# Kernel tuning notes

Measured on AMD Instinct MI355X. Metric: run time of the kernel, lower is better.

The kernel has to match this reference:

```python
"""Hybrid decoder block: parallel multi-scale causal pooling mixer and native sparse attention (NSA),
merged by per-channel sigmoid gates (Griffin-style), followed by one output projection.

Inputs: x (BATCH, SEQ, D_MODEL) float32 plus per-layer parameters stacked over DEPTH.
Output: (BATCH, SEQ, D_MODEL) = final RMSNorm of the residual stream.
"""
import jax, jax.numpy as jnp
from jax import lax
import numpy as np

D_MODEL = 2048
BATCH = 1
SEQ = 8192
DEPTH = 1

POOL_WIDTH = D_MODEL // 2
POOL_WINDOWS = (2, 4, 8, 16)
N_POOL_GROUPS = len(POOL_WINDOWS)
POOL_GROUP = POOL_WIDTH // N_POOL_GROUPS
N_Q_HEADS = 16
N_KV_HEADS = 4
GROUP = N_Q_HEADS // N_KV_HEADS
HEAD_DIM = D_MODEL // N_Q_HEADS
NSA_WIDTH = N_Q_HEADS * HEAD_DIM
KV_WIDTH = N_KV_HEADS * HEAD_DIM
CMP_BLOCK = 32
CMP_STRIDE = 16
CMP_HIDDEN = 2 * HEAD_DIM
SEL_BLOCK = 64
N_SEL = 16
WINDOW = 512
Q_BLOCK = 128
ROPE_THETA = 10000.0
EPS = 1e-6
NEG = -1e30
FORCE = 1e6
N_BRANCHES = 2
IN_SPLITS = (POOL_WIDTH, POOL_WIDTH, NSA_WIDTH, KV_WIDTH, KV_WIDTH, KV_WIDTH, KV_WIDTH,
             KV_WIDTH, KV_WIDTH, NSA_WIDTH, 3 * N_Q_HEADS)
D_IN = sum(IN_SPLITS)


def rmsnorm(x, w):
    xf = x.astype(jnp.float32)
    y = xf * lax.rsqrt(jnp.mean(xf * xf, axis=-1, keepdims=True) + EPS)
    return (y * w.astype(jnp.float32)).astype(x.dtype)


def rope(x, pos):
    half = HEAD_DIM // 2
    inv = ROPE_THETA ** (-jnp.arange(half, dtype=jnp.float32) / half)
    ang = pos.astype(jnp.float32)[:, None] * inv[None, :]
    cos = jnp.cos(ang)[None, :, None, :]
    sin = jnp.sin(ang)[None, :, None, :]
    xf = x.astype(jnp.float32)
    x1, x2 = xf[..., :half], xf[..., half:]
    return jnp.concatenate([x1 * cos - x2 * sin, x2 * cos + x1 * sin], axis=-1).astype(x.dtype)


def pool_mixer(u, mix, scale):
    b, s, _ = u.shape
    ug = u.reshape(b, s, N_POOL_GROUPS, POOL_GROUP)
    uf = ug.astype(jnp.float32)
    c = jnp.pad(jnp.cumsum(uf, axis=1), ((0, 0), (1, 0), (0, 0), (0, 0)))
    t = np.arange(s)
    win = np.array(POOL_WINDOWS)
    lo = np.maximum(t[:, None] + 1 - win[None, :], 0)
    cnt = jnp.asarray(np.minimum(t[:, None] + 1, win[None, :]).astype(np.float32))
    c_lo = c[:, lo, np.arange(N_POOL_GROUPS)[None, :]]
    mean = (c[:, 1:] - c_lo) / cnt[None, :, :, None]
    pooled = (mean - uf).astype(u.dtype)
    z = jnp.einsum("bsgc,gcd->bsgd", pooled, mix).reshape(b, s, POOL_WIDTH)
    return z * scale


def compress(kraw, pe, w1, w2):
    s = kraw.shape[1]
    n_cmp = (s - CMP_BLOCK) // CMP_STRIDE + 1
    idx = np.arange(n_cmp)[:, None] * CMP_STRIDE + np.arange(CMP_BLOCK)[None, :]
    kb = kraw[:, idx] + pe[None, None, :, None, :]
    hdn = jax.nn.silu(jnp.einsum("bnlhd,ldf->bnhf", kb, w1))
    return jnp.einsum("bnhf,fe->bnhe", hdn, w2)


def nsa_attention(q, kc, vc, ks, vs, kw, vw, gates):
    b, s = q.shape[0], q.shape[1]
    n_cmp = kc.shape[1]
    n_blk = s // SEL_BLOCK
    n_sel = min(N_SEL, n_blk)
    scale = HEAD_DIM ** -0.5
    cmp_end = jnp.arange(n_cmp) * CMP_STRIDE + CMP_BLOCK - 1
    ratio = SEL_BLOCK // CMP_STRIDE
    sub = CMP_BLOCK // CMP_STRIDE
    sel_idx = (np.arange(n_blk)[:, None, None] * ratio + np.arange(ratio)[None, :, None]
               - np.arange(sub)[None, None, :]).reshape(n_blk, ratio * sub)
    sel_valid = jnp.asarray((sel_idx >= 0) & (sel_idx < n_cmp))
    sel_idx = np.clip(sel_idx, 0, n_cmp - 1)
    ks_blk = ks.reshape(b, n_blk, SEL_BLOCK, N_KV_HEADS, HEAD_DIM).transpose(0, 3, 1, 2, 4)
    vs_blk = vs.reshape(b, n_blk, SEL_BLOCK, N_KV_HEADS, HEAD_DIM).transpose(0, 3, 1, 2, 4)
    kw_pad = jnp.pad(kw, ((0, 0), (WINDOW, 0), (0, 0), (0, 0)))
    vw_pad = jnp.pad(vw, ((0, 0), (WINDOW, 0), (0, 0), (0, 0)))
    gather = jax.vmap(jax.vmap(lambda kt, ix: kt[ix]))
    jblk = jnp.arange(n_blk)

    def block(i):
        s0 = i * Q_BLOCK
        qb = lax.dynamic_slice_in_dim(q, s0, Q_BLOCK, axis=1)
        gb = lax.dynamic_slice_in_dim(gates, s0, Q_BLOCK, axis=1)
        tpos = s0 + jnp.arange(Q_BLOCK)
        sc = jnp.einsum("bqhgd,bnhd->bhgqn", qb, kc, preferred_element_type=jnp.float32) * scale
        cvalid = cmp_end[None, :] <= tpos[:, None]
        p_c = jnp.where(cvalid, jax.nn.softmax(jnp.where(cvalid, sc, NEG), axis=-1), 0.0)
        o_c = jnp.einsum("bhgqn,bnhe->bqhge", p_c.astype(vc.dtype), vc)
        imp_c = p_c.sum(axis=2)
        imp = jnp.where(sel_valid, imp_c[..., sel_idx], 0.0).sum(-1)
        jt = (tpos // SEL_BLOCK)[:, None]
        forced = (jblk[None, :] == 0) | (jblk[None, :] == jt) | (jblk[None, :] == jt - 1)
        imp = jnp.where(forced, FORCE, imp)
        imp = jnp.where(jblk[None, :] > jt, NEG, imp)
        _, top = lax.top_k(imp, n_sel)
        kg = gather(ks_blk, top)
        vg = gather(vs_blk, top)
        kpos = top[..., None] * SEL_BLOCK + jnp.arange(SEL_BLOCK)
        svalid = kpos <= tpos[None, None, :, None, None]
        ss = jnp.einsum("bqhgd,bhqnld->bhgqnl", qb, kg, preferred_element_type=jnp.float32) * scale
        ss = jnp.where(svalid[:, :, None], ss, NEG)
        p_s = jax.nn.softmax(ss.reshape(ss.shape[:4] + (-1,)), axis=-1).reshape(ss.shape)
        o_s = jnp.einsum("bhgqnl,bhqnle->bqhge", p_s.astype(vg.dtype), vg)
        kwb = lax.dynamic_slice_in_dim(kw_pad, s0, WINDOW + Q_BLOCK, axis=1)
        vwb = lax.dynamic_slice_in_dim(vw_pad, s0, WINDOW + Q_BLOCK, axis=1)
        wpos = s0 - WINDOW + jnp.arange(WINDOW + Q_BLOCK)
        diff = tpos[:, None] - wpos[None, :]
        wvalid = (diff >= 0) & (diff < WINDOW) & (wpos[None, :] >= 0)
        sw = jnp.einsum("bqhgd,bkhd->bhgqk", qb, kwb, preferred_element_type=jnp.float32) * scale
        p_w = jax.nn.softmax(jnp.where(wvalid, sw, NEG), axis=-1)
        o_w = jnp.einsum("bhgqk,bkhe->bqhge", p_w.astype(vwb.dtype), vwb)
        return gb[..., 0:1] * o_c + gb[..., 1:2] * o_s + gb[..., 2:3] * o_w

    out = lax.map(block, jnp.arange(s // Q_BLOCK))
    return out.transpose(1, 0, 2, 3, 4, 5).reshape(b, s, NSA_WIDTH)


def setup_inputs(seed: int = 0) -> dict:
    key = jax.random.key(seed)
    ks = jax.random.split(key, 20)
    f32 = jnp.float32
    nrm = lambda k, shape, fan: jax.random.normal(k, shape, f32) * (fan ** -0.5)
    L = DEPTH
    return {
        "x": jax.random.normal(ks[0], (BATCH, SEQ, D_MODEL), f32),
        "norm_w": 1.0 + 0.05 * jax.random.normal(ks[1], (L, D_MODEL), f32),
        "w_in": nrm(ks[2], (L, D_MODEL, D_IN), D_MODEL),
        "pool_mix": nrm(ks[3], (L, N_POOL_GROUPS, POOL_GROUP, POOL_GROUP), POOL_GROUP),
        "pool_scale": 1.0 + 0.1 * jax.random.normal(ks[4], (L, POOL_WIDTH), f32),
        "cmp_pe_k": 0.1 * jax.random.normal(ks[5], (L, CMP_BLOCK, HEAD_DIM), f32),
        "cmp_w1_k": nrm(ks[6], (L, CMP_BLOCK, HEAD_DIM, CMP_HIDDEN), CMP_BLOCK * HEAD_DIM),
        "cmp_w2_k": nrm(ks[7], (L, CMP_HIDDEN, HEAD_DIM), CMP_HIDDEN),
        "cmp_pe_v": 0.1 * jax.random.normal(ks[8], (L, CMP_BLOCK, HEAD_DIM), f32),
        "cmp_w1_v": nrm(ks[9], (L, CMP_BLOCK, HEAD_DIM, CMP_HIDDEN), CMP_BLOCK * HEAD_DIM),
        "cmp_w2_v": nrm(ks[10], (L, CMP_HIDDEN, HEAD_DIM), CMP_HIDDEN),
        "w_pool_out": nrm(ks[11], (L, POOL_WIDTH, D_MODEL), POOL_WIDTH),
        "w_nsa_out": nrm(ks[12], (L, NSA_WIDTH, D_MODEL), NSA_WIDTH),
        "w_merge": nrm(ks[13], (L, D_MODEL, N_BRANCHES * D_MODEL), D_MODEL),
        "b_merge": 0.01 * jax.random.normal(ks[14], (L, N_BRANCHES * D_MODEL), f32),
        "w_out": nrm(ks[15], (L, D_MODEL, D_MODEL), D_MODEL),
        "final_norm_w": 1.0 + 0.05 * jax.random.normal(ks[16], (D_MODEL,), f32),
    }


def reference(x, norm_w, w_in, pool_mix, pool_scale, cmp_pe_k, cmp_w1_k, cmp_w2_k,
              cmp_pe_v, cmp_w1_v, cmp_w2_v, w_pool_out, w_nsa_out, w_merge, b_merge,
              w_out, final_norm_w):
    b, s, _ = x.shape
    pos = jnp.arange(s)
    n_cmp = (s - CMP_BLOCK) // CMP_STRIDE + 1
    cmp_pos = jnp.arange(n_cmp) * CMP_STRIDE + CMP_BLOCK - 1
    split_at = np.cumsum(IN_SPLITS)[:-1].tolist()
    for layer in range(DEPTH):
        h = rmsnorm(x, norm_w[layer])
        proj = h @ w_in[layer]
        (u_pool, g_pool, q, kc_raw, vc_raw, k_sel, v_sel, k_win, v_win,
         g_nsa, g_br) = jnp.split(proj, split_at, axis=-1)
        y_pool = pool_mixer(u_pool, pool_mix[layer], pool_scale[layer]) * jax.nn.silu(g_pool)
        y_a = y_pool @ w_pool_out[layer]
        heads = lambda t, n: t.reshape(b, s, n, HEAD_DIM)
        qh = rope(heads(q, N_Q_HEADS), pos).reshape(b, s, N_KV_HEADS, GROUP, HEAD_DIM)
        kc = rope(compress(heads(kc_raw, N_KV_HEADS), cmp_pe_k[layer], cmp_w1_k[layer],
                           cmp_w2_k[layer]), cmp_pos)
        vc = compress(heads(vc_raw, N_KV_HEADS), cmp_pe_v[layer], cmp_w1_v[layer], cmp_w2_v[layer])
        ksh = rope(heads(k_sel, N_KV_HEADS), pos)
        kwh = rope(heads(k_win, N_KV_HEADS), pos)
        gates = jax.nn.sigmoid(g_br).reshape(b, s, N_KV_HEADS, GROUP, 3)
        o_nsa = nsa_attention(qh, kc, vc, ksh, heads(v_sel, N_KV_HEADS), kwh,
                              heads(v_win, N_KV_HEADS), gates)
        y_b = (o_nsa * jax.nn.silu(g_nsa)) @ w_nsa_out[layer]
        gm = jax.nn.sigmoid(h @ w_merge[layer] + b_merge[layer]).reshape(b, s, N_BRANCHES, D_MODEL)
        merged = gm[:, :, 0] * y_a + gm[:, :, 1] * y_b
        x = x + merged @ w_out[layer]
    return rmsnorm(x, final_norm_w)
```

## Files before the change

kernel.hip:

```cpp
#include <hip/hip_runtime.h>
#include <cstdio>
#include <cstdint>

#define LAS __attribute__((address_space(3)))
#define GAS __attribute__((address_space(1)))
typedef unsigned short bf16_t;
typedef short bf16x8 __attribute__((ext_vector_type(8)));
typedef short s16x4 __attribute__((ext_vector_type(4)));
typedef float f32x4 __attribute__((ext_vector_type(4)));
typedef float f32x16 __attribute__((ext_vector_type(16)));
typedef unsigned u32x4 __attribute__((ext_vector_type(4)));
typedef unsigned u32x2 __attribute__((ext_vector_type(2)));
typedef float f32x2_t __attribute__((ext_vector_type(2)));
typedef __bf16 bf16x2_t __attribute__((ext_vector_type(2)));

#ifndef EXP_QKT2
#define EXP_QKT2 0
#endif
#ifndef DUP_PHASE
#define DUP_PHASE -1
#endif
#ifndef N_LAUNCHES_PER_PHASE
#define N_LAUNCHES_PER_PHASE 0
#endif

constexpr int S = 8192, DM = 2048, NCAT = 13568;
constexpr int HD = 128, NKV = 4, NCMP = 511;
constexpr float EPS = 1e-6f;

constexpr size_t MiB = 1u << 20;
constexpr size_t WS_CTL = 0, CTL_BYTES = 1 * MiB;
constexpr size_t WS_WCAT = 1 * MiB;
constexpr size_t WS_SLAB = WS_WCAT;
constexpr size_t WS_ONSA = WS_WCAT;
constexpr size_t WS_MIXT = 54 * MiB;
constexpr size_t WS_WPOT = 55 * MiB;
constexpr size_t WS_WNOT = 59 * MiB;
constexpr size_t WS_WOT  = 67 * MiB;
constexpr size_t WS_W1KT = 75 * MiB, WS_W1VT = 77 * MiB;
constexpr size_t WS_W2KT = 79 * MiB, WS_W2VT = 79 * MiB + 65536;
constexpr size_t WS_B1P  = 80 * MiB + 262144;
// ... 1 lines not shown
constexpr size_t WS_KC   = 79 * MiB + 262144, WS_VC = 79 * MiB + 786432;
constexpr size_t WS_ROPE = 81 * MiB;
constexpr size_t WS_SSQ  = 85 * MiB;
constexpr size_t WS_H    = 86 * MiB;
constexpr size_t WS_U    = 118 * MiB, WS_GP = 134 * MiB;
constexpr size_t WS_YAG  = WS_U;
constexpr size_t WS_Q    = 150 * MiB;
constexpr size_t WS_KCR  = 182 * MiB, WS_VCR = 190 * MiB, WS_KS = 198 * MiB, WS_VS = 206 * MiB, WS_KW = 214 * MiB, WS_VW = 222 * MiB;
constexpr size_t WS_GN   = 230 * MiB;
constexpr size_t WS_GBR  = 262 * MiB;
constexpr size_t WS_K8S = 198 * MiB, WS_K8W = 202 * MiB;
constexpr size_t WS_V8S = 206 * MiB, WS_V8W = 210 * MiB;
constexpr size_t WS_V8TS = 214 * MiB, WS_V8TW = 218 * MiB;
constexpr size_t WS_ONSA8 = WS_WCAT + 32 * MiB;
constexpr float   ONSA_SCALE = 64.f, WNO_SCALE = 64.f;
constexpr size_t WS_Q8   = 266 * MiB;
constexpr size_t WS_END  = 282 * MiB;
constexpr int CW_BAR = 4096;

constexpr int RING_BYTES = 131072;
constexpr int LDSCTL_OFF = RING_BYTES, MISC_OFF = LDSCTL_OFF + 320;
constexpr int LDS_BYTES = 147456;
constexpr int NWAVES = 8;

#define LDS_WAIT() asm volatile("s_waitcnt lgkmcnt(0)" ::: "memory")
#define VM_WAIT() asm volatile("s_waitcnt vmcnt(0)" ::: "memory")

__device__ __forceinline__ unsigned cvtpk(float lo, float hi) { f32x2_t v = {lo, hi}; bf16x2_t b = __builtin_convertvector(v, bf16x2_t); return __builtin_bit_cast(unsigned, b); }
__device__ __forceinline__ float sat8(float x) { return __builtin_amdgcn_fmed3f(x, -448.f, 448.f); }
__device__ __forceinline__ unsigned cvt4_fp8(float a, float b, float c, float d) { int w = __builtin_amdgcn_cvt_pk_fp8_f32(a, b, 0, false); return (unsigned)__builtin_amdgcn_cvt_pk_fp8_f32(c, d, w, true); }
// ... 88 lines not shown
    __device__ __forceinline__ size_t ka(int t) const { return (size_t)t * (BK * 2); } };
struct AddrCmp { int ntile;
    __device__ __forceinline__ const char* A(const char* b, const Unit& u) const { return b + (size_t)(u.pm >> 3) * (8 * MiB) + (size_t)((u.pm >> 1) & 3) * (2 * MiB) + (size_t)(u.pm & 1) * (256 * 4096) + ka(u.pn * ntile); }
    __device__ __forceinline__ const char* B(const char* b, const Unit& u) const { return b + (size_t)(u.pm >> 3) * (2 * MiB) + (size_t)u.pn * ntile * (BK * 2); }
    __device__ __forceinline__ size_t ka(int t) const { return (size_t)t * (BK * 2); } };
struct StaticOrder {
    int nM, nN, nwg, G, c;
    __host__ __device__ void init(int M, int N, int G_, int c_) { nM = M / BM; nN = N / BM; nwg = nM * nN; G = G_; c = c_; }
    __host__ __device__ bool next(int i, Unit& u) const {
        const long L = (long)i * G + c; if (L >= nwg) return false;
        int wgid = (int)L; { const int q = nwg / NXCD, r = nwg % NXCD, xcd = wgid % NXCD, off = wgid / NXCD; wgid = (xcd < r ? xcd * (q + 1) : r * (q + 1) + (xcd - r) * q) + off; }
        const int nig = WGM * nN, gid = wgid / nig, fm = gid * WGM, gsz = (nM - fm) < WGM ? (nM - fm) : WGM;
        u.pm = fm + ((wgid % nig) % gsz); u.pn = (wgid % nig) / gsz; return true;
    }
};
template <class Epi, bool ALIGN_EPI, class Addr>
__device__ __forceinline__ void gemm_phase(LAS unsigned char* lds, const Gemm g, const StaticOrder& S, const Epi& E, const Addr& AD) {
    const int tid = otid(), wid = __builtin_amdgcn_readfirstlane(tid >> 6), lane = tid & 63, wr = wid >> 2, wc = wid & 3, fr = lane & 15, fq = lane >> 4;
    const int K = g.K, nt = K / BK;
    unsigned voffA[2], voffB[2];
#pragma unroll
    for (int i = 0; i < 2; ++i) { int R, C; stage_rc(tid * 16 + i * 8192, R, C); const int Rb = (R & ~31) + perm32(R & 31);
        voffA[i] = (unsigned)(R * g.lda + C) * 2u; voffB[i] = (unsigned)(Rb * g.ldb + C) * 2u; }
    const size_t kstep = (size_t)(BK * 2);
    const size_t hA = (size_t)HALF * g.lda * 2, hB = (size_t)HALF * g.ldb * 2;
    const unsigned ldsw = (unsigned)wid * 1024u;
    const int aoff = lds_byte(wr * 64 + fr, fq * 8), boff = lds_byte(wc * 32 + fr, fq * 8);
#define PG8_SA(b, h) (((b) * 2 + (h)) * HTB)
#define PG8_SB(b, h) ((4 + (b) * 2 + (h)) * HTB)
#define PG8_STAGE(bufoff, gbase, voff) do { _Pragma("unroll") for (int _i = 0; _i < 2; ++_i) \
        __builtin_amdgcn_global_load_lds((const unsigned*)((const char*)(gbase) + (voff)[_i]), (LAS unsigned*)(lds + (bufoff) + ldsw + _i * 8192), 16, 0, 0); } while (0)
#define PG8_LDA(dst, b, h) do { _Pragma("unroll") for (int m = 0; m < 4; ++m) _Pragma("unroll") for (int k = 0; k < 2; ++k) dst[m][k] = *(const LAS bf16x8*)(lds + PG8_SA(b, h) + aoff + m * 2048 + k * 1024); } while (0)
#define PG8_LDB(dst, b, h) do { _Pragma("unroll") for (int n = 0; n < 2; ++n) _Pragma("unroll") for (int k = 0; k < 2; ++k) dst[n][k] = *(const LAS bf16x8*)(lds + PG8_SB(b, h) + boff + n * 2048 + k * 1024); } while (0)
#define PG8_MMA(ai, bj, At, Bt) do { __builtin_amdgcn_s_setprio(1); _Pragma("unroll") for (int m = 0; m < 4; ++m) _Pragma("unroll") for (int n = 0; n < 2; ++n) _Pragma("unroll") for (int k = 0; k < 2; ++k) \
        acc[ai][bj][m][n] = __builtin_amdgcn_mfma_f32_16x16x32_bf16(Bt[n][k], At[m][k], acc[ai][bj][m][n], 0, 0, 0); __builtin_amdgcn_s_setprio(0); } while (0)
#define PG8_WAIT_V(n) asm volatile("s_waitcnt vmcnt(" #n ")" ::: "memory")
#define PG8_WAIT_L(n) asm volatile("s_waitcnt lgkmcnt(" #n ")" ::: "memory")
#define PG8_BAR __builtin_amdgcn_s_barrier()
#define PG8_SCHED __builtin_amdgcn_sched_barrier(0)
    Unit cur, nxt; int ui = 0;
    if (!S.next(0, cur)) return;
    f32x4 acc[2][2][4][2];
#pragma unroll
    for (int a = 0; a < 2; ++a)
#pragma unroll
        for (int b = 0; b < 2; ++b)
#pragma unroll
            for (int m = 0; m < 4; ++m)
#pragma unroll
                for (int n = 0; n < 2; ++n) acc[a][b][m][n] = (f32x4){0.f, 0.f, 0.f, 0.f};
    bf16x8 At[4][2], B0[2][2], B1[2][2];
    const char* cA = AD.A((const char*)g.A, cur); const char* cB = AD.B((const char*)g.Bt, cur);
    PG8_STAGE(PG8_SB(0, 0), cB, voffB); PG8_STAGE(PG8_SB(0, 1), cB + hB, voffB); PG8_STAGE(PG8_SA(0, 0), cA, voffA); PG8_STAGE(PG8_SA(0, 1), cA + hA, voffA);
    if (wr == 1) PG8_BAR;
    PG8_WAIT_V(2); PG8_BAR;
    PG8_STAGE(PG8_SB(1, 0), cB + kstep, voffB); PG8_STAGE(PG8_SA(1, 0), cA + kstep, voffA); PG8_STAGE(PG8_SB(1, 1), cB + hB + kstep, voffB);
    PG8_WAIT_V(6); PG8_BAR;
    for (;;) {
        const bool has_next = S.next(ui + 1, nxt);
        const char* nA = has_next ? AD.A((const char*)g.A, nxt) : cA; const char* nB = has_next ? AD.B((const char*)g.Bt, nxt) : cB;
        for (int t = 0; t < nt; t += 2) {
            const bool last = (t == nt - 2);
            const char* a1 = cA + AD.ka(t) + kstep;
            const char* a2 = last ? nA : cA + AD.ka(t + 2); const char* b2 = last ? nB : cB + (size_t)(t + 2) * kstep;
            const char* a3 = a2 + kstep; const char* b3 = b2 + kstep;
            PG8_LDB(B0, 0, 0); PG8_LDB(B1, 0, 1); PG8_SCHED; PG8_LDA(At, 0, 0); PG8_STAGE(PG8_SA(1, 1), a1 + hA, voffA);
            PG8_WAIT_V(8); PG8_WAIT_L(0); PG8_BAR; PG8_MMA(0, 0, At, B0); PG8_MMA(0, 1, At, B1); PG8_BAR; PG8_SCHED;
            PG8_LDA(At, 0, 1); PG8_STAGE(PG8_SB(0, 0), b2, voffB); PG8_STAGE(PG8_SB(0, 1), b2 + hB, voffB); PG8_STAGE(PG8_SA(0, 0), a2, voffA);
            PG8_WAIT_V(8); PG8_WAIT_L(0); PG8_BAR; PG8_MMA(1, 0, At, B0); PG8_MMA(1, 1, At, B1); PG8_BAR; PG8_SCHED;
            PG8_LDB(B0, 1, 0); PG8_LDB(B1, 1, 1); PG8_SCHED; PG8_LDA(At, 1, 0); PG8_STAGE(PG8_SA(0, 1), a2 + hA, voffA);
            PG8_WAIT_V(8); PG8_WAIT_L(0); PG8_BAR; PG8_MMA(0, 0, At, B0); PG8_MMA(0, 1, At, B1); PG8_BAR; PG8_SCHED;
            PG8_LDA(At, 1, 1); PG8_STAGE(PG8_SB(1, 0), b3, voffB); PG8_STAGE(PG8_SB(1, 1), b3 + hB, voffB); PG8_STAGE(PG8_SA(1, 0), a3, voffA);
            PG8_WAIT_V(8); PG8_WAIT_L(0); PG8_BAR; PG8_MMA(1, 0, At, B0); PG8_MMA(1, 1, At, B1); PG8_BAR; PG8_SCHED;
        }
        if constexpr (ALIGN_EPI) { if (wr == 0) PG8_BAR; }
        E(acc, cur, wr, wc, fr, fq);
        if (!has_next) break;
#pragma unroll
        for (int a = 0; a < 2; ++a)
#pragma unroll
            for (int b = 0; b < 2; ++b)
#pragma unroll
                for (int m = 0; m < 4; ++m)
#pragma unroll
                    for (int n = 0; n < 2; ++n) acc[a][b][m][n] = (f32x4){0.f, 0.f, 0.f, 0.f};
        cur = nxt; cA = nA; cB = nB; ++ui;
        if constexpr (ALIGN_EPI) { if (wr == 1) PG8_BAR; }
    }
    PG8_WAIT_V(0);
    if constexpr (!ALIGN_EPI) { if (wr == 0) PG8_BAR; }
    PG8_BAR;
#undef PG8_SA
#undef PG8_SB
#undef PG8_STAGE
#undef PG8_LDA
#undef PG8_LDB
#undef PG8_MMA
#undef PG8_WAIT_V
#undef PG8_WAIT_L
#undef PG8_BAR
#undef PG8_SCHED
}
typedef int v8i_g __attribute__((ext_vector_type(8)));
typedef int v4i_g __attribute__((ext_vector_type(4)));
template <class Epi>
__device__ __forceinline__ void gemm_phase2(LAS unsigned char* lds, const Gemm g0, const Gemm g1, const StaticOrder& S, const Epi& E) {
    int tid = otid(); const int wid = __builtin_amdgcn_readfirstlane(tid >> 6), lane = tid & 63, wr = wid >> 2, wc = wid & 3, fr = lane & 15, fq = lane >> 4;
#define PG8_MKOFF(vA, vB, G) do { _Pragma("unroll") for (int i_ = 0; i_ < 2; ++i_) { int R_, C_; stage_rc(tid * 16 + i_ * 8192, R_, C_); const int Rb_ = (R_ & ~31) + perm32(R_ & 31); \
        (vA)[i_] = (unsigned)(R_ * (G).lda + C_) * 2u; (vB)[i_] = (unsigned)(Rb_ * (G).ldb + C_) * 2u; } } while (0)
    const size_t kstep = (size_t)(BK * 2);
    const size_t hA0 = (size_t)HALF * g0.lda * 2, hB0 = (size_t)HALF * g0.ldb * 2, hA1 = hA0, hB1 = hB0;
    unsigned ldsw = (unsigned)wid * 1024u;
    int aoff = lds_byte(wr * 64 + fr, fq * 8), boff = lds_byte(wc * 32 + fr, fq * 8);
#define PG8_SA(b, h) (((b) * 2 + (h)) * HTB)
#define PG8_SB(b, h) ((4 + (b) * 2 + (h)) * HTB)
#define PG8_STAGE(bufoff, gbase, voff) do { _Pragma("unroll") for (int _i = 0; _i < 2; ++_i) \
        __builtin_amdgcn_global_load_lds((const unsigned*)((const char*)(gbase) + (voff)[_i]), (LAS unsigned*)(lds + (bufoff) + ldsw + _i * 8192), 16, 0, 0); } while (0)
#define PG8_LDA(dst, b, h) do { _Pragma("unroll") for (int m = 0; m < 4; ++m) _Pragma("unroll") for (int k = 0; k < 2; ++k) dst[m][k] = *(const LAS bf16x8*)(lds + PG8_SA(b, h) + aoff + m * 2048 + k * 1024); } while (0)
#define PG8_LDB(dst, b, h) do { _Pragma("unroll") for (int n = 0; n < 2; ++n) _Pragma("unroll") for (int k = 0; k < 2; ++k) dst[n][k] = *(const LAS bf16x8*)(lds + PG8_SB(b, h) + boff + n * 2048 + k * 1024); } while (0)
// ... 65 lines not shown
#undef PG8_WAIT_L
#undef PG8_BAR
#undef PG8_SCHED
#undef PG8_MKOFF
#undef PG8_LD8
#undef PG8_LDA8
#undef PG8_LDB8
}
}

typedef f32x4 Acc[2][2][4][2];
__device__ __forceinline__ u32x4 pack8(f32x4 a, f32x4 b) { u32x4 w; w.x = cvtpk(a[0], a[1]); w.y = cvtpk(a[2], a[3]); w.z = cvtpk(b[0], b[1]); w.w = cvtpk(b[2], b[3]); return w; }
__device__ __forceinline__ void unpack8(u32x4 w, f32x4& a, f32x4& b) { a = (f32x4){bflo(w.x), bfhi(w.x), bflo(w.y), bfhi(w.y)}; b = (f32x4){bflo(w.z), bfhi(w.z), bflo(w.w), bfhi(w.w)}; }

struct EpiInProj {
    unsigned char* ws; bf16_t* gm; const float* bmerge;
    __device__ __forceinline__ void operator()(const Acc& acc, const pg8::Unit& u, int wr, int wc, int fr, int fq) const {
        const int pn = u.pn;
        bf16_t* dst; int ldc, cb, mode; size_t bjs = 128; unsigned char* dst8 = nullptr;
        if (pn < 4)       { dst = (bf16_t*)(ws + WS_U);   ldc = 1024; cb = pn * 256;        mode = 0; }
        else if (pn < 8)  { dst = (bf16_t*)(ws + WS_GP);  ldc = 1024; cb = (pn - 4) * 256;  mode = 1; }
        else if (pn < 16) { dst = (bf16_t*)(ws + WS_Q);   ldc = 2048; cb = (pn - 8) * 256;  mode = 3; dst8 = ws + WS_Q8; }
        else if (pn < 28) { const int k = (pn - 16) >> 1; dst = (bf16_t*)(ws + WS_KCR + (size_t)k * (8 * MiB)); ldc = 512; cb = ((pn - 16) & 1) * 256; mode = (k == 2 || k == 4) ? 3 : 0;
                            if (k < 2) { ldc = 128; cb = 0; bjs = (size_t)S * 128; dst += (size_t)((pn - 16) & 1) * 2 * S * 128; }
                            else { dst8 = ws + (k == 2 ? WS_K8S : k == 3 ? WS_V8S : k == 4 ? WS_K8W : WS_V8W); dst = nullptr; } }
        else if (pn < 36) { dst = (bf16_t*)(ws + WS_GN);  ldc = 2048; cb = (pn - 28) * 256; mode = 1; }
        else if (pn < 52) { dst = gm;                     ldc = 4096; cb = (pn - 36) * 256; mode = 2; }
        else              { dst = (bf16_t*)(ws + WS_GBR); ldc = 256;  cb = 0;               mode = 4; }
        const int row0 = u.pm * 256 + wr * 64 + fr, cl = wc * 32 + 8 * fq, col0 = cb + cl;
        const float* rcos = (const float*)(ws + WS_ROPE); const float* rsin = rcos + (size_t)S * 64;
#pragma unroll
        for (int ai = 0; ai < 2; ++ai)
#pragma unroll
            for (int m = 0; m < 4; ++m) {
                const int row = row0 + ai * 128 + m * 16;
                bf16_t* rowp = dst + (size_t)row * ldc + col0;
                f32x4 cs0, cs1, sn0, sn1;
                if (mode == 3) { const int i0 = (cl & 127) >> 1; cs0 = *(const f32x4*)(rcos + (size_t)row * 64 + i0); sn0 = *(const f32x4*)(rsin + (size_t)row * 64 + i0); }
#pragma unroll
                for (int bj = 0; bj < 2; ++bj) {
                    f32x4 v0 = acc[ai][bj][m][0], v1 = acc[ai][bj][m][1];
                    if (mode == 1) { for (int e = 0; e < 4; ++e) { v0[e] = siluf_(v0[e]); v1[e] = siluf_(v1[e]); } }
                    else if (mode == 2 || mode == 4) { if (mode == 2) { v0 = v0 + *(const f32x4*)(bmerge + col0 + bj * 128); v1 = v1 + *(const f32x4*)(bmerge + col0 + bj * 128 + 4); } for (int e = 0; e < 4; ++e) { v0[e] = sigmoidf_(v0[e]); v1[e] = sigmoidf_(v1[e]); } }
                    else if (mode == 3) {
                        f32x4 o0, o1;
                        o0[0] = v0[0] * cs0[0] - v0[1] * sn0[0]; o0[1] = v0[1] * cs0[0] + v0[0] * sn0[0];
                        o0[2] = v0[2] * cs0[1] - v0[3] * sn0[1]; o0[3] = v0[3] * cs0[1] + v0[2] * sn0[1];
                        o1[0] = v1[0] * cs0[2] - v1[1] * sn0[2]; o1[1] = v1[1] * cs0[2] + v1[0] * sn0[2];
                        o1[2] = v1[2] * cs0[3] - v1[3] * sn0[3]; o1[3] = v1[3] * cs0[3] + v1[2] * sn0[3];
                        v0 = o0; v1 = o1;
                    }
                    if (dst) *(u32x4*)(rowp + bj * bjs) = pack8(v0, v1);
                    if (dst8) { u32x2 w8; w8.x = cvt4_fp8(sat8(v0[0]), sat8(v0[1]), sat8(v0[2]), sat8(v0[3])); w8.y = cvt4_fp8(sat8(v1[0]), sat8(v1[1]), sat8(v1[2]), sat8(v1[3])); *(u32x2*)(dst8 + (size_t)row * ldc + col0 + bj * 128) = w8; }
                }
            }
    }
// ... 109 lines not shown
            if (f8scale > 0.f) { u32x2 o8; o8.x = cvt4_fp8(sat8(s[0 * 32] * f8scale), sat8(s[1 * 32] * f8scale), sat8(s[2 * 32] * f8scale), sat8(s[3 * 32] * f8scale)); o8.y = cvt4_fp8(sat8(s[4 * 32] * f8scale), sat8(s[5 * 32] * f8scale), sat8(s[6 * 32] * f8scale), sat8(s[7 * 32] * f8scale));
                *(GAS u32x2*)((unsigned char*)WT + (size_t)(row_off + dr) * ldt + k0 + 8 * c) = o8; }
            else *(GAS u32x4*)(WT + (size_t)(row_off + dr) * ldt + k0 + 8 * c) = o; } }
    LDS_WAIT(); asm volatile("" ::: "memory");
}

__device__ __forceinline__ void p0_prologue(const Frame& F, const Args& a) {
    unsigned char* ws = a.ws;
    LAS float* scr = (LAS float*)(F.lds + F.wave * 8192);
    const int gw = F.vcu * NWAVES + F.wave, NGW = F.G * NWAVES, lane = F.lane;
    constexpr int I_WIN = 32 * 258, I_WM = 32 * 128;
    for (int it = gw; it < I_WIN + I_WM; it += NGW) {
        int r = it;
        if (r < I_WIN) { const int kb = r / 258, nb = 32 + r % 258, n0 = nb * 32;
            const bool perm = (n0 >= 2048 && n0 < 4096) || (n0 >= 5120 && n0 < 5632) || (n0 >= 6144 && n0 < 6656);
            transpose_item(a.in[2], 9264, 9264, (bf16_t*)(ws + WS_WCAT), 2048, nb >= 288 ? 4096 : 0, perm, scr, kb, nb, lane); continue; } r -= I_WIN;
        transpose_item(a.in[13], 4096, 4096, (bf16_t*)(ws + WS_WCAT), 2048, 9216, false, scr, r / 128, r % 128, lane);
    }
    {
        const float* win = a.in[2]; const float* mix = a.in[3]; bf16_t* WC = (bf16_t*)(ws + WS_WCAT); const int r = lane & 31, hh = lane >> 5;
        for (int it = gw; it < 1024; it += NGW) {
            const int g = it >> 8, d0 = ((it >> 5) & 7) * 32, kin0 = (it & 31) * 64;
            f32x16 acc0 = f32x16{}, acc1 = f32x16{};
            const float* ap = mix + (size_t)g * 65536 + (size_t)(8 * hh) * 256 + d0 + r;
            const float* bp0 = win + (size_t)(kin0 + r) * 9264 + g * 256 + 8 * hh; const float* bp1 = bp0 + (size_t)32 * 9264;
#pragma unroll 4
            for (int k = 0; k < 16; ++k) {
                f32x4 a0, a1;
#pragma unroll
                for (int j = 0; j < 4; ++j) { a0[j] = ap[(size_t)(k * 16 + j) * 256]; a1[j] = ap[(size_t)(k * 16 + 4 + j) * 256]; }
                const u32x4 af = pack8(a0, a1), b0 = pack8(*(const f32x4*)(bp0 + k * 16), *(const f32x4*)(bp0 + k * 16 + 4)), b1 = pack8(*(const f32x4*)(bp1 + k * 16), *(const f32x4*)(bp1 + k * 16 + 4));
                acc0 = __builtin_amdgcn_mfma_f32_32x32x16_bf16(__builtin_bit_cast(bf16x8, af), __builtin_bit_cast(bf16x8, b0), acc0, 0, 0, 0);
                acc1 = __builtin_amdgcn_mfma_f32_32x32x16_bf16(__builtin_bit_cast(bf16x8, af), __builtin_bit_cast(bf16x8, b1), acc1, 0, 0, 0);
            }
#pragma unroll
            for (int e = 0; e < 16; ++e) { int ee = e; asm volatile("" : "+v"(ee)); bf16_t* rowp = WC + (size_t)(g * 256 + d0 + crow(ee, hh)) * 2048 + kin0 + r;
                const float v0 = acc0[e], v1 = acc1[e], n0_ = dpp_x1f(v0), n1_ = dpp_x1f(v1);
                if ((r & 1) == 0) { *(unsigned*)rowp = cvtpk(v0, n0_); *(unsigned*)(rowp + 32) = cvtpk(v1, n1_); } }
        }
    }
    for (int i = gw * 64 + lane; i < 53248; i += NGW * 64) *(GAS u32x4*)(ws + WS_WCAT + (size_t)13360 * 4096 + (size_t)i * 16) = (u32x4){0u, 0u, 0u, 0u};
    {
        const float* x = a.in[0]; const float* nw = a.in[1]; bf16_t* H = (bf16_t*)(ws + WS_H);
        f32x4 wv[8];
#pragma unroll
        for (int j = 0; j < 8; ++j) wv[j] = *((const f32x4*)nw + lane + 64 * j);
        for (int m = gw; m < S; m += NGW) {
            const f32x4* xr = (const f32x4*)(x + (size_t)m * DM) + lane; f32x4 v[8]; float s = 0.f;
#pragma unroll
            for (int j = 0; j < 8; ++j) { v[j] = xr[64 * j]; s += (v[j][0] * v[j][0] + v[j][1] * v[j][1]) + (v[j][2] * v[j][2] + v[j][3] * v[j][3]); }
            const float rstd = 1.0f / sqrtf(wave_sum(s) * (1.f / DM) + EPS);
            u32x2* o = (u32x2*)(H + (size_t)m * DM) + lane;
#pragma unroll
            for (int j = 0; j < 8; ++j) { const f32x4 y = v[j] * rstd * wv[j]; u32x2 w; w.x = cvtpk(y[0], y[1]); w.y = cvtpk(y[2], y[3]); o[64 * j] = w; }
        }
    }
    {
        float* rcos = (float*)(ws + WS_ROPE); float* rsin = rcos + (size_t)S * 64;
        for (int e = gw * 64 + lane; e < S * 64; e += NGW * 64) {
            const int pos = e >> 6, i = e & 63;
            double inv = 1.0, b = 0.86596432336006535;
            for (int k = i; k; k >>= 1) { if (k & 1) inv *= b; b *= b; }
            const double t = (double)pos * inv * 0.15915494309189535;
            const float fr = (float)(t - floor(t));
            rcos[e] = __builtin_amdgcn_cosf(fr); rsin[e] = __builtin_amdgcn_sinf(fr);
        }
    }
}
__device__ __forceinline__ void p1_late_weights(const Frame& F, const Args& a, int cw, int NCW) {
// ... 497 lines not shown
    for (int u = F.tid; u < (LDS_BYTES - LDSCTL_OFF) / 4; u += NWAVES * 64) ((LAS unsigned*)(F.lds + LDSCTL_OFF))[u] = 0u;
    __syncthreads();
    XcdBarrier bar; bar.bar = (unsigned*)(ws + WS_CTL) + CW_BAR; bar.x = 0; bar.st = nullptr;
#if !N_LAUNCHES_PER_PHASE
    bar = xcd_barrier_post((unsigned*)(ws + WS_CTL) + CW_BAR, MISC + 8);
#endif
    const int lo = args.ph_lo, hi = args.ph_hi;
#define IN(k) (lo <= (k) && (k) < hi && (F.tid = otid(), F.lane = F.tid & 63, true))
#define SEAM(k) do { if (IN(k) && IN((k) + 1)) xcd_barrier(bar); } while (0)
    bf16_t* const GM = (bf16_t*)args.out;

    for (int rep_ = 0; rep_ < (DUP_PHASE == 0 ? 2 : 1); ++rep_) if (IN(0)) { if (rep_) xcd_barrier(bar); p0_prologue(F, args); } SEAM(0);
    for (int rep_ = 0; rep_ < (DUP_PHASE == 1 ? 2 : 1); ++rep_) if (IN(1)) { if (rep_) xcd_barrier(bar);
        pg8::Gemm g{(const bf16_t*)(ws + WS_H), (const bf16_t*)(ws + WS_WCAT), 2048, 2048, 2048};
        pg8::StaticOrder So; So.init(S, NCAT, F.G, (int)blockIdx.x);
        EpiInProj E{ws, GM, args.in[14]};
        pg8::AddrAffine AD{(size_t)256 * 2048 * 2, (size_t)256 * 2048 * 2};
        pg8::gemm_phase<EpiInProj, true>(F.lds, g, So, E, AD);
        { const int nun = (So.nwg + F.G - 1) / F.G, full = So.nwg - (nun - 1) * F.G;
          const int base = full < F.G ? full : 0; if ((int)blockIdx.x >= base) p1_late_weights(F, args, ((int)blockIdx.x - base) * NWAVES + F.wave, (F.G - base) * NWAVES); }
    } SEAM(1);
    for (int rep_ = 0; rep_ < (DUP_PHASE == 2 ? 2 : 1); ++rep_) if (IN(2)) { if (rep_) xcd_barrier(bar);
        pg8::Gemm g{(const bf16_t*)(ws + WS_KCR), (const bf16_t*)(ws + WS_W1KT), 2048, 4096, 4096 / NSPLIT};
        pg8::StaticOrder So; So.init(16 * 256, NSPLIT * 256, F.G, (int)blockIdx.x);
        EpiSlab E{(float*)(ws + WS_SLAB)};
        pg8::AddrCmp AD{(4096 / NSPLIT) / 64};
        pg8::gemm_phase<EpiSlab, false>(F.lds, g, So, E, AD);
        { const int base = F.G > So.nwg ? So.nwg : 0; if ((int)blockIdx.x >= base) { p2_ypool(F, ws, args.in[4], ((int)blockIdx.x - base) * NWAVES + F.wave, (F.G - base) * NWAVES); p2_vt8(F, ws, ((int)blockIdx.x - base) * NWAVES + F.wave, (F.G - base) * NWAVES); } }
        if (blockIdx.x == F.G - 1) { const float* b1p = (const float*)(ws + WS_B1P); float* b1 = (float*)(ws + WS_B1); const int t = F.tid; float s = 0.f;
            for (int c = 0; c < 64; ++c) s += b1p[((t >> 8) * 64 + c) * 256 + (t & 255)];
            b1[t] = s; }
    } SEAM(2);
    for (int rep_ = 0; rep_ < (DUP_PHASE == 3 ? 2 : 1); ++rep_) if (IN(3)) { if (rep_) xcd_barrier(bar);
// ... 47 lines not shown
```

Before: 997.1 us.

## Split input projection so Q and selected/window K/V columns use FP8 scaled MFMA

The fused input-projection GEMM is split in two. The Q and selected/window K/V output columns (4096 of them) move to a second GEMM pass that uses fp8 operands with v_mfma_scale_f32_16x16x128_f8f6f4. The normed activations are also written as fp8, and those weight columns are transposed into a separate scaled fp8 buffer. The epilogue column mapping is remapped and the accumulators are rescaled by 1/64. This halves operand bandwidth and raises MFMA throughput for those columns, at the cost of lower precision, an extra fp8 activation write, a second GEMM tile schedule with its own tail, and possible accuracy risk from saturating to ±448.

Result: faster. 964.1 us (-3.3%).

```diff
diff --git a/kernel.hip b/kernel.hip
--- a/kernel.hip
+++ b/kernel.hip
@@ -24,7 +24,7 @@
 #define N_LAUNCHES_PER_PHASE 0
 #endif
 
-constexpr int S = 8192, DM = 2048, NCAT = 13568;
+constexpr int S = 8192, DM = 2048, NCAT = 9472;
 constexpr int HD = 128, NKV = 4, NCMP = 511;
 constexpr float EPS = 1e-6f;
 
@@ -56,6 +56,9 @@
 constexpr size_t WS_V8TS = 214 * MiB, WS_V8TW = 218 * MiB;
 constexpr size_t WS_ONSA8 = WS_WCAT + 32 * MiB;
 constexpr float   ONSA_SCALE = 64.f, WNO_SCALE = 64.f;
+constexpr size_t WS_H8   = 214 * MiB;
+constexpr size_t WS_W8   = 38 * MiB;
+constexpr float   W8_SCALE = 64.f;
 constexpr size_t WS_Q8   = 266 * MiB;
 constexpr size_t WS_END  = 282 * MiB;
 constexpr int CW_BAR = 4096;
@@ -174,7 +177,9 @@
         u.pm = fm + ((wgid % nig) % gsz); u.pn = (wgid % nig) / gsz; return true;
     }
 };
-template <class Epi, bool ALIGN_EPI, class Addr>
+typedef int v8i_g __attribute__((ext_vector_type(8)));
+typedef int v4i_g __attribute__((ext_vector_type(4)));
+template <class Epi, bool ALIGN_EPI, class Addr, bool FP8 = false>
 __device__ __forceinline__ void gemm_phase(LAS unsigned char* lds, const Gemm g, const StaticOrder& S, const Epi& E, const Addr& AD) {
     const int tid = otid(), wid = __builtin_amdgcn_readfirstlane(tid >> 6), lane = tid & 63, wr = wid >> 2, wc = wid & 3, fr = lane & 15, fq = lane >> 4;
     const int K = g.K, nt = K / BK;
@@ -192,12 +197,26 @@
         __builtin_amdgcn_global_load_lds((const unsigned*)((const char*)(gbase) + (voff)[_i]), (LAS unsigned*)(lds + (bufoff) + ldsw + _i * 8192), 16, 0, 0); } while (0)
 #define PG8_LDA(dst, b, h) do { _Pragma("unroll") for (int m = 0; m < 4; ++m) _Pragma("unroll") for (int k = 0; k < 2; ++k) dst[m][k] = *(const LAS bf16x8*)(lds + PG8_SA(b, h) + aoff + m * 2048 + k * 1024); } while (0)
 #define PG8_LDB(dst, b, h) do { _Pragma("unroll") for (int n = 0; n < 2; ++n) _Pragma("unroll") for (int k = 0; k < 2; ++k) dst[n][k] = *(const LAS bf16x8*)(lds + PG8_SB(b, h) + boff + n * 2048 + k * 1024); } while (0)
-#define PG8_MMA(ai, bj, At, Bt) do { __builtin_amdgcn_s_setprio(1); _Pragma("unroll") for (int m = 0; m < 4; ++m) _Pragma("unroll") for (int n = 0; n < 2; ++n) _Pragma("unroll") for (int k = 0; k < 2; ++k) \
+#define PG8_LD8(p_) __builtin_shufflevector(*(const LAS v4i_g*)(p_), *(const LAS v4i_g*)((p_) + 1024), 0, 1, 2, 3, 4, 5, 6, 7)
+#define PG8_LDA8(dst, b, h) do { _Pragma("unroll") for (int m = 0; m < 4; ++m) dst[m] = PG8_LD8(lds + PG8_SA(b, h) + aoff + m * 2048); } while (0)
+#define PG8_LDB8(dst, b, h) do { _Pragma("unroll") for (int n = 0; n < 2; ++n) dst[n] = PG8_LD8(lds + PG8_SB(b, h) + boff + n * 2048); } while (0)
+#define PG8_MMA16(ai, bj, At, Bt) do { __builtin_amdgcn_s_setprio(1); _Pragma("unroll") for (int m = 0; m < 4; ++m) _Pragma("unroll") for (int n = 0; n < 2; ++n) _Pragma("unroll") for (int k = 0; k < 2; ++k) \
         acc[ai][bj][m][n] = __builtin_amdgcn_mfma_f32_16x16x32_bf16(Bt[n][k], At[m][k], acc[ai][bj][m][n], 0, 0, 0); __builtin_amdgcn_s_setprio(0); } while (0)
+#define PG8_MMA8(ai, bj, At, Bt) do { __builtin_amdgcn_s_setprio(1); _Pragma("unroll") for (int m = 0; m < 4; ++m) _Pragma("unroll") for (int n = 0; n < 2; ++n) \
+        asm volatile("v_mfma_scale_f32_16x16x128_f8f6f4 %0, %1, %2, %0, %3, %3 op_sel_hi:[0,0,0]" : "+v"(acc[ai][bj][m][n]) : "v"(Bt[n]), "v"(At[m]), "v"(sc8_)); __builtin_amdgcn_s_setprio(0); } while (0)
 #define PG8_WAIT_V(n) asm volatile("s_waitcnt vmcnt(" #n ")" ::: "memory")
 #define PG8_WAIT_L(n) asm volatile("s_waitcnt lgkmcnt(" #n ")" ::: "memory")
 #define PG8_BAR __builtin_amdgcn_s_barrier()
 #define PG8_SCHED __builtin_amdgcn_sched_barrier(0)
+#define PG8_KBODY(LDA_, LDB_, MMA_, At, B0, B1) do { \
+            LDB_(B0, 0, 0); LDB_(B1, 0, 1); PG8_SCHED; LDA_(At, 0, 0); PG8_STAGE(PG8_SA(1, 1), a1 + hA, voffA); \
+            PG8_WAIT_V(8); PG8_WAIT_L(0); PG8_BAR; MMA_(0, 0, At, B0); MMA_(0, 1, At, B1); PG8_BAR; PG8_SCHED; \
+            LDA_(At, 0, 1); PG8_STAGE(PG8_SB(0, 0), b2, voffB); PG8_STAGE(PG8_SB(0, 1), b2 + hB, voffB); PG8_STAGE(PG8_SA(0, 0), a2, voffA); \
+            PG8_WAIT_V(8); PG8_WAIT_L(0); PG8_BAR; MMA_(1, 0, At, B0); MMA_(1, 1, At, B1); PG8_BAR; PG8_SCHED; \
+            LDB_(B0, 1, 0); LDB_(B1, 1, 1); PG8_SCHED; LDA_(At, 1, 0); PG8_STAGE(PG8_SA(0, 1), a2 + hA, voffA); \
+            PG8_WAIT_V(8); PG8_WAIT_L(0); PG8_BAR; MMA_(0, 0, At, B0); MMA_(0, 1, At, B1); PG8_BAR; PG8_SCHED; \
+            LDA_(At, 1, 1); PG8_STAGE(PG8_SB(1, 0), b3, voffB); PG8_STAGE(PG8_SB(1, 1), b3 + hB, voffB); PG8_STAGE(PG8_SA(1, 0), a3, voffA); \
+            PG8_WAIT_V(8); PG8_WAIT_L(0); PG8_BAR; MMA_(1, 0, At, B0); MMA_(1, 1, At, B1); PG8_BAR; PG8_SCHED; } while (0)
     Unit cur, nxt; int ui = 0;
     if (!S.next(0, cur)) return;
     f32x4 acc[2][2][4][2];
@@ -209,7 +228,7 @@
             for (int m = 0; m < 4; ++m)
 #pragma unroll
                 for (int n = 0; n < 2; ++n) acc[a][b][m][n] = (f32x4){0.f, 0.f, 0.f, 0.f};
-    bf16x8 At[4][2], B0[2][2], B1[2][2];
+    bf16x8 At16[4][2], B016[2][2], B116[2][2]; v8i_g At8[4], B08[2], B18[2]; const int sc8_ = 0x7F7F7F7F;
     const char* cA = AD.A((const char*)g.A, cur); const char* cB = AD.B((const char*)g.Bt, cur);
     PG8_STAGE(PG8_SB(0, 0), cB, voffB); PG8_STAGE(PG8_SB(0, 1), cB + hB, voffB); PG8_STAGE(PG8_SA(0, 0), cA, voffA); PG8_STAGE(PG8_SA(0, 1), cA + hA, voffA);
     if (wr == 1) PG8_BAR;
@@ -224,16 +243,10 @@
             const char* a1 = cA + AD.ka(t) + kstep;
             const char* a2 = last ? nA : cA + AD.ka(t + 2); const char* b2 = last ? nB : cB + (size_t)(t + 2) * kstep;
             const char* a3 = a2 + kstep; const char* b3 = b2 + kstep;
-            PG8_LDB(B0, 0, 0); PG8_LDB(B1, 0, 1); PG8_SCHED; PG8_LDA(At, 0, 0); PG8_STAGE(PG8_SA(1, 1), a1 + hA, voffA);
-            PG8_WAIT_V(8); PG8_WAIT_L(0); PG8_BAR; PG8_MMA(0, 0, At, B0); PG8_MMA(0, 1, At, B1); PG8_BAR; PG8_SCHED;
-            PG8_LDA(At, 0, 1); PG8_STAGE(PG8_SB(0, 0), b2, voffB); PG8_STAGE(PG8_SB(0, 1), b2 + hB, voffB); PG8_STAGE(PG8_SA(0, 0), a2, voffA);
-            PG8_WAIT_V(8); PG8_WAIT_L(0); PG8_BAR; PG8_MMA(1, 0, At, B0); PG8_MMA(1, 1, At, B1); PG8_BAR; PG8_SCHED;
-            PG8_LDB(B0, 1, 0); PG8_LDB(B1, 1, 1); PG8_SCHED; PG8_LDA(At, 1, 0); PG8_STAGE(PG8_SA(0, 1), a2 + hA, voffA);
-            PG8_WAIT_V(8); PG8_WAIT_L(0); PG8_BAR; PG8_MMA(0, 0, At, B0); PG8_MMA(0, 1, At, B1); PG8_BAR; PG8_SCHED;
-            PG8_LDA(At, 1, 1); PG8_STAGE(PG8_SB(1, 0), b3, voffB); PG8_STAGE(PG8_SB(1, 1), b3 + hB, voffB); PG8_STAGE(PG8_SA(1, 0), a3, voffA);
-            PG8_WAIT_V(8); PG8_WAIT_L(0); PG8_BAR; PG8_MMA(1, 0, At, B0); PG8_MMA(1, 1, At, B1); PG8_BAR; PG8_SCHED;
+            if constexpr (FP8) PG8_KBODY(PG8_LDA8, PG8_LDB8, PG8_MMA8, At8, B08, B18); else PG8_KBODY(PG8_LDA, PG8_LDB, PG8_MMA16, At16, B016, B116);
         }
         if constexpr (ALIGN_EPI) { if (wr == 0) PG8_BAR; }
+        if constexpr (FP8) asm volatile("s_nop 15\n\ts_nop 7" ::: "memory");
         E(acc, cur, wr, wc, fr, fq);
         if (!has_next) break;
 #pragma unroll
@@ -255,14 +268,17 @@
 #undef PG8_STAGE
 #undef PG8_LDA
 #undef PG8_LDB
-#undef PG8_MMA
+#undef PG8_MMA16
+#undef PG8_MMA8
+#undef PG8_KBODY
+#undef PG8_LD8
+#undef PG8_LDA8
+#undef PG8_LDB8
 #undef PG8_WAIT_V
 #undef PG8_WAIT_L
 #undef PG8_BAR
 #undef PG8_SCHED
 }
-typedef int v8i_g __attribute__((ext_vector_type(8)));
-typedef int v4i_g __attribute__((ext_vector_type(4)));
 template <class Epi>
 __device__ __forceinline__ void gemm_phase2(LAS unsigned char* lds, const Gemm g0, const Gemm g1, const StaticOrder& S, const Epi& E) {
     int tid = otid(); const int wid = __builtin_amdgcn_readfirstlane(tid >> 6), lane = tid & 63, wr = wid >> 2, wc = wid & 3, fr = lane & 15, fq = lane >> 4;
@@ -358,19 +374,20 @@
 __device__ __forceinline__ void unpack8(u32x4 w, f32x4& a, f32x4& b) { a = (f32x4){bflo(w.x), bfhi(w.x), bflo(w.y), bfhi(w.y)}; b = (f32x4){bflo(w.z), bfhi(w.z), bflo(w.w), bfhi(w.w)}; }
 
 struct EpiInProj {
-    unsigned char* ws; bf16_t* gm; const float* bmerge;
+    unsigned char* ws; bf16_t* gm; const float* bmerge; int pn_off;
     __device__ __forceinline__ void operator()(const Acc& acc, const pg8::Unit& u, int wr, int wc, int fr, int fq) const {
-        const int pn = u.pn;
-        bf16_t* dst; int ldc, cb, mode; size_t bjs = 128; unsigned char* dst8 = nullptr;
+        const int pn = u.pn + pn_off;
+        bf16_t* dst; int ldc, cb, mode; size_t bjs = 128; unsigned char* dst8 = nullptr; float ascale = 1.0f;
         if (pn < 4)       { dst = (bf16_t*)(ws + WS_U);   ldc = 1024; cb = pn * 256;        mode = 0; }
         else if (pn < 8)  { dst = (bf16_t*)(ws + WS_GP);  ldc = 1024; cb = (pn - 4) * 256;  mode = 1; }
-        else if (pn < 16) { dst = (bf16_t*)(ws + WS_Q);   ldc = 2048; cb = (pn - 8) * 256;  mode = 3; dst8 = ws + WS_Q8; }
-        else if (pn < 28) { const int k = (pn - 16) >> 1; dst = (bf16_t*)(ws + WS_KCR + (size_t)k * (8 * MiB)); ldc = 512; cb = ((pn - 16) & 1) * 256; mode = (k == 2 || k == 4) ? 3 : 0;
-                            if (k < 2) { ldc = 128; cb = 0; bjs = (size_t)S * 128; dst += (size_t)((pn - 16) & 1) * 2 * S * 128; }
-                            else { dst8 = ws + (k == 2 ? WS_K8S : k == 3 ? WS_V8S : k == 4 ? WS_K8W : WS_V8W); dst = nullptr; } }
-        else if (pn < 36) { dst = (bf16_t*)(ws + WS_GN);  ldc = 2048; cb = (pn - 28) * 256; mode = 1; }
-        else if (pn < 52) { dst = gm;                     ldc = 4096; cb = (pn - 36) * 256; mode = 2; }
-        else              { dst = (bf16_t*)(ws + WS_GBR); ldc = 256;  cb = 0;               mode = 4; }
+        else if (pn < 12) { const int k = (pn - 8) >> 1; dst = (bf16_t*)(ws + WS_KCR + (size_t)k * (8 * MiB)); mode = 0;
+                            ldc = 128; cb = 0; bjs = (size_t)S * 128; dst += (size_t)((pn - 8) & 1) * 2 * S * 128; }
+        else if (pn < 20) { dst = (bf16_t*)(ws + WS_GN);  ldc = 2048; cb = (pn - 12) * 256; mode = 1; }
+        else if (pn < 36) { dst = gm;                     ldc = 4096; cb = (pn - 20) * 256; mode = 2; }
+        else if (pn < 37) { dst = (bf16_t*)(ws + WS_GBR); ldc = 256;  cb = 0;               mode = 4; }
+        else if (pn < 45) { dst = (bf16_t*)(ws + WS_Q);   ldc = 2048; cb = (pn - 37) * 256; mode = 3; dst8 = ws + WS_Q8; ascale = 1.0f / W8_SCALE; }
+        else              { const int k = (pn - 45) >> 1;
+                            dst = nullptr; dst8 = ws + (k == 0 ? WS_K8S : k == 1 ? WS_V8S : k == 2 ? WS_K8W : WS_V8W); ldc = 512; cb = ((pn - 45) & 1) * 256; mode = (k == 0 || k == 2) ? 3 : 0; ascale = 1.0f / W8_SCALE; }
         const int row0 = u.pm * 256 + wr * 64 + fr, cl = wc * 32 + 8 * fq, col0 = cb + cl;
         const float* rcos = (const float*)(ws + WS_ROPE); const float* rsin = rcos + (size_t)S * 64;
 #pragma unroll
@@ -383,7 +400,7 @@
                 if (mode == 3) { const int i0 = (cl & 127) >> 1; cs0 = *(const f32x4*)(rcos + (size_t)row * 64 + i0); sn0 = *(const f32x4*)(rsin + (size_t)row * 64 + i0); }
 #pragma unroll
                 for (int bj = 0; bj < 2; ++bj) {
-                    f32x4 v0 = acc[ai][bj][m][0], v1 = acc[ai][bj][m][1];
+                    f32x4 v0 = acc[ai][bj][m][0] * ascale, v1 = acc[ai][bj][m][1] * ascale;
                     if (mode == 1) { for (int e = 0; e < 4; ++e) { v0[e] = siluf_(v0[e]); v1[e] = siluf_(v1[e]); } }
                     else if (mode == 2 || mode == 4) { if (mode == 2) { v0 = v0 + *(const f32x4*)(bmerge + col0 + bj * 128); v1 = v1 + *(const f32x4*)(bmerge + col0 + bj * 128 + 4); } for (int e = 0; e < 4; ++e) { v0[e] = sigmoidf_(v0[e]); v1[e] = sigmoidf_(v1[e]); } }
                     else if (mode == 3) {
@@ -523,8 +540,11 @@
         int r = it;
         if (r < I_WIN) { const int kb = r / 258, nb = 32 + r % 258, n0 = nb * 32;
             const bool perm = (n0 >= 2048 && n0 < 4096) || (n0 >= 5120 && n0 < 5632) || (n0 >= 6144 && n0 < 6656);
-            transpose_item(a.in[2], 9264, 9264, (bf16_t*)(ws + WS_WCAT), 2048, nb >= 288 ? 4096 : 0, perm, scr, kb, nb, lane); continue; } r -= I_WIN;
-        transpose_item(a.in[13], 4096, 4096, (bf16_t*)(ws + WS_WCAT), 2048, 9216, false, scr, r / 128, r % 128, lane);
+            if (n0 >= 2048 && n0 < 4096) transpose_item(a.in[2], 9264, 9264, (bf16_t*)(ws + WS_W8), 2048, -2048, perm, scr, kb, nb, lane, W8_SCALE);
+            else if (n0 >= 5120 && n0 < 7168) transpose_item(a.in[2], 9264, 9264, (bf16_t*)(ws + WS_W8), 2048, -3072, perm, scr, kb, nb, lane, W8_SCALE);
+            else transpose_item(a.in[2], 9264, 9264, (bf16_t*)(ws + WS_WCAT), 2048, n0 < 2048 ? 0 : n0 < 5120 ? -2048 : (nb >= 288 ? 0 : -4096), perm, scr, kb, nb, lane);
+            continue; } r -= I_WIN;
+        transpose_item(a.in[13], 4096, 4096, (bf16_t*)(ws + WS_WCAT), 2048, 5120, false, scr, r / 128, r % 128, lane);
     }
     {
         const float* win = a.in[2]; const float* mix = a.in[3]; bf16_t* WC = (bf16_t*)(ws + WS_WCAT); const int r = lane & 31, hh = lane >> 5;
@@ -548,9 +568,9 @@
                 if ((r & 1) == 0) { *(unsigned*)rowp = cvtpk(v0, n0_); *(unsigned*)(rowp + 32) = cvtpk(v1, n1_); } }
         }
     }
-    for (int i = gw * 64 + lane; i < 53248; i += NGW * 64) *(GAS u32x4*)(ws + WS_WCAT + (size_t)13360 * 4096 + (size_t)i * 16) = (u32x4){0u, 0u, 0u, 0u};
+    for (int i = gw * 64 + lane; i < 53248; i += NGW * 64) *(GAS u32x4*)(ws + WS_WCAT + (size_t)9264 * 4096 + (size_t)i * 16) = (u32x4){0u, 0u, 0u, 0u};
     {
-        const float* x = a.in[0]; const float* nw = a.in[1]; bf16_t* H = (bf16_t*)(ws + WS_H);
+        const float* x = a.in[0]; const float* nw = a.in[1]; bf16_t* H = (bf16_t*)(ws + WS_H); unsigned char* H8 = ws + WS_H8;
         f32x4 wv[8];
 #pragma unroll
         for (int j = 0; j < 8; ++j) wv[j] = *((const f32x4*)nw + lane + 64 * j);
@@ -561,7 +581,8 @@
             const float rstd = 1.0f / sqrtf(wave_sum(s) * (1.f / DM) + EPS);
             u32x2* o = (u32x2*)(H + (size_t)m * DM) + lane;
 #pragma unroll
-            for (int j = 0; j < 8; ++j) { const f32x4 y = v[j] * rstd * wv[j]; u32x2 w; w.x = cvtpk(y[0], y[1]); w.y = cvtpk(y[2], y[3]); o[64 * j] = w; }
+            for (int j = 0; j < 8; ++j) { const f32x4 y = v[j] * rstd * wv[j]; u32x2 w; w.x = cvtpk(y[0], y[1]); w.y = cvtpk(y[2], y[3]); o[64 * j] = w;
+                *(unsigned*)(H8 + (size_t)m * DM + (lane + 64 * j) * 4) = cvt4_fp8(sat8(y[0]), sat8(y[1]), sat8(y[2]), sat8(y[3])); }
         }
     }
     {
@@ -1089,9 +1110,16 @@
     for (int rep_ = 0; rep_ < (DUP_PHASE == 1 ? 2 : 1); ++rep_) if (IN(1)) { if (rep_) xcd_barrier(bar);
         pg8::Gemm g{(const bf16_t*)(ws + WS_H), (const bf16_t*)(ws + WS_WCAT), 2048, 2048, 2048};
         pg8::StaticOrder So; So.init(S, NCAT, F.G, (int)blockIdx.x);
-        EpiInProj E{ws, GM, args.in[14]};
+        EpiInProj E{ws, GM, args.in[14], 0};
         pg8::AddrAffine AD{(size_t)256 * 2048 * 2, (size_t)256 * 2048 * 2};
         pg8::gemm_phase<EpiInProj, true>(F.lds, g, So, E, AD);
+        {
+            pg8::Gemm g8{(const bf16_t*)(ws + WS_H8), (const bf16_t*)(ws + WS_W8), 1024, 1024, 1024};
+            pg8::StaticOrder S8; S8.init(S, 4096, F.G, (int)blockIdx.x);
+            EpiInProj E8{ws, GM, args.in[14], 37};
+            pg8::AddrAffine AD8{(size_t)256 * 1024 * 2, (size_t)256 * 1024 * 2};
+            pg8::gemm_phase<EpiInProj, true, pg8::AddrAffine, true>(F.lds, g8, S8, E8, AD8);
+        }
         { const int nun = (So.nwg + F.G - 1) / F.G, full = So.nwg - (nun - 1) * F.G;
           const int base = full < F.G ? full : 0; if ((int)blockIdx.x >= base) p1_late_weights(F, args, ((int)blockIdx.x - base) * NWAVES + F.wave, (F.G - base) * NWAVES); }
     } SEAM(1);
```
